# Kernel tuning notes

Hardware: AMD Instinct MI355X
Metric: run time of the kernel (lower is better)

The kernel has to match this reference:

```python
import math
import jax
import jax.numpy as jnp
from jax import lax


D_MODEL = 1024
BATCH = 2
SEQ = 16384
DEPTH = 4

GRID_W = 64
CTX_LEN = 256
N_MIXERS = 3
D_FF = 4 * D_MODEL
NORM_EPS = 1e-6

DN_K_HEADS = 8
DN_V_HEADS = 16
DN_HEAD_K = 128
DN_HEAD_V = 128
DN_GROUP = DN_V_HEADS // DN_K_HEADS
DN_K_DIM = DN_K_HEADS * DN_HEAD_K
DN_V_DIM = DN_V_HEADS * DN_HEAD_V
DN_QKV_DIM = 2 * DN_K_DIM + DN_V_DIM
DN_IN_DIM = DN_QKV_DIM + DN_V_DIM + 4 * DN_V_HEADS
SHORT_CONV = 5
DN_CHUNK = 64

GLA_HEADS = 4
GLA_K_DIM = D_MODEL // 2
GLA_V_DIM = D_MODEL
GLA_HEAD_K = GLA_K_DIM // GLA_HEADS
GLA_HEAD_V = GLA_V_DIM // GLA_HEADS
GLA_GATE_RANK = 16
GLA_GATE_NORMALIZER = 16.0
GLA_IN_DIM = 2 * GLA_K_DIM + 2 * GLA_V_DIM + 2 * GLA_GATE_RANK
GLA_CHUNK = 64

ATTN_Q_HEADS = 8
ATTN_KV_HEADS = 2
ATTN_HEAD_DIM = 128
ATTN_GROUP = ATTN_Q_HEADS // ATTN_KV_HEADS
ATTN_Q_DIM = ATTN_Q_HEADS * ATTN_HEAD_DIM
ATTN_KV_DIM = ATTN_KV_HEADS * ATTN_HEAD_DIM
ATTN_IN_DIM = ATTN_Q_DIM + 2 * ATTN_KV_DIM
Q_BLOCK = 128
ROPE_THETA = 10000.0


F32 = jnp.float32


def rms_norm(x, g):
    xf = x.astype(F32)
    y = xf * lax.rsqrt(jnp.mean(xf * xf, axis=-1, keepdims=True) + NORM_EPS)
    return (y * g.astype(F32)).astype(x.dtype)


def l2_normalize(x):
    xf = x.astype(F32)
    return xf * lax.rsqrt(jnp.sum(xf * xf, axis=-1, keepdims=True) + NORM_EPS)


def modulate(h, shift, scale):
    return h * (1.0 + scale) + shift


def squared_relu_ffn(h, w1, w2):
    return jnp.square(jax.nn.relu(h @ w1)) @ w2


def short_conv(u, w):
    n = u.shape[1]
    pad = SHORT_CONV // 2
    up = jnp.pad(u, ((0, 0), (pad, pad), (0, 0)))
    out = up[:, 0:n] * w[:, 0]
    for tap in range(1, SHORT_CONV):
        out = out + up[:, tap:tap + n] * w[:, tap]
    return out


def to_chunks(t, chunk):
    b, h, n = t.shape[:3]
    t = t.reshape((b, h, n // chunk, chunk) + t.shape[3:])
    return jnp.moveaxis(t, 2, 0)


def from_chunks(t):
    t = jnp.moveaxis(t, 0, 2)
    b, h, nc, chunk = t.shape[:4]
    return t.reshape((b, h, nc * chunk) + t.shape[4:])


def time_flip(t):
    return jnp.flip(t, axis=2)


def identity(t):
    return t


def axial_rope_tables(n_rows):
    row = jnp.repeat(jnp.arange(n_rows), GRID_W).astype(F32)
    col = jnp.tile(jnp.arange(GRID_W), n_rows).astype(F32)
    axis_dim = ATTN_HEAD_DIM // 2
    inv_freq = jnp.power(ROPE_THETA, -jnp.arange(0, axis_dim, 2, dtype=F32) / axis_dim)
    ang_row = row[:, None] * inv_freq
    ang_col = col[:, None] * inv_freq
    return jnp.cos(ang_row), jnp.sin(ang_row), jnp.cos(ang_col), jnp.sin(ang_col)


def rotate_pairs(x, cos, sin):
    x1, x2 = jnp.split(x, 2, axis=-1)
    cs, sn = cos[:, None, :], sin[:, None, :]
    return jnp.concatenate([x1 * cs - x2 * sn, x1 * sn + x2 * cs], axis=-1)


def apply_axial_rope(x, tables):
    cos_r, sin_r, cos_c, sin_c = tables
    xf = x.astype(F32)
    half = ATTN_HEAD_DIM // 2
    y = jnp.concatenate([rotate_pairs(xf[..., :half], cos_r, sin_r),
                         rotate_pairs(xf[..., half:], cos_c, sin_c)], axis=-1)
    return y.astype(x.dtype)


def gated_delta_rule(q, k, v, g, beta, state):
    c = DN_CHUNK
    tri = jnp.tril(jnp.ones((c, c), dtype=bool))
    strict = jnp.tril(jnp.ones((c, c), dtype=bool), -1)
    eye = jnp.eye(c, dtype=F32)

    def step(s, xs):
        qc, kc, vc, gc, bc = xs
        qc = jnp.repeat(qc, DN_GROUP, axis=1)
        kc = jnp.repeat(kc, DN_GROUP, axis=1)
        gcum = jnp.cumsum(gc, axis=-1)
        decay = jnp.exp(jnp.where(tri, gcum[..., :, None] - gcum[..., None, :], -jnp.inf))
        kk = jnp.einsum('bhid,bhjd->bhij', kc, kc)
        m = jnp.where(strict, bc[..., :, None] * kk * decay, 0.0)
        rhs = jnp.concatenate([vc * bc[..., None], kc * (bc * jnp.exp(gcum))[..., None]], axis=-1)
        sol = lax.linalg.triangular_solve(eye + m, rhs, left_side=True, lower=True, unit_diagonal=True)
        u, w = sol[..., :DN_HEAD_V], sol[..., DN_HEAD_V:]
        v_new = u - jnp.einsum('bhid,bhdv->bhiv', w, s)
        a_qk = jnp.einsum('bhid,bhjd->bhij', qc, kc) * decay
        o = (jnp.einsum('bhid,bhdv->bhiv', qc * jnp.exp(gcum)[..., None], s)
             + jnp.einsum('bhij,bhjv->bhiv', a_qk, v_new))
        tail = jnp.exp(gcum[..., -1:] - gcum)
        s = (s * jnp.exp(gcum[..., -1])[..., None, None]
             + jnp.einsum('bhjd,bhjv->bhdv', kc * tail[..., None], v_new))
        return s, o

    xs = (to_chunks(q, c), to_chunks(k, c), to_chunks(v, c), to_chunks(g, c), to_chunks(beta, c))
    state, o = lax.scan(step, state, xs)
    return from_chunks(o), state


def gla_rule(q, k, v, gk, state):
    c = GLA_CHUNK
    tri = jnp.tril(jnp.ones((c, c), dtype=bool))[:, :, None]

    def step(s, xs):
        qc, kc, vc, gc = xs
        bcum = jnp.cumsum(gc, axis=-2)
        rel = jnp.exp(jnp.where(tri, bcum[..., :, None, :] - bcum[..., None, :, :], -jnp.inf))
        a_qk = jnp.einsum('bhid,bhjd,bhijd->bhij', qc, kc, rel)
        o = (jnp.einsum('bhij,bhjv->bhiv', a_qk, vc)
             + jnp.einsum('bhid,bhdv->bhiv', qc * jnp.exp(bcum), s))
        last = bcum[..., -1:, :]
        s = (s * jnp.exp(last[..., 0, :])[..., None]
             + jnp.einsum('bhjd,bhjv->bhdv', kc * jnp.exp(last - bcum), vc))
        return s, o

    xs = (to_chunks(q, c), to_chunks(k, c), to_chunks(v, c), to_chunks(gk, c))
    state, o = lax.scan(step, state, xs)
    return from_chunks(o), state


def deltanet_mixer(hx, hc, w_in, conv_w, a_log, dt_bias, norm_g, w_out, with_ctx_out):
    def project(h):
        bsz, n, _ = h.shape
        p = h @ w_in
        qkv = jax.nn.silu(short_conv(p[..., :DN_QKV_DIM], conv_w))
        z = p[..., DN_QKV_DIM:DN_QKV_DIM + DN_V_DIM]
        ab = p[..., DN_QKV_DIM + DN_V_DIM:].astype(F32)
        q = l2_normalize(qkv[..., :DN_K_DIM].reshape(bsz, n, DN_K_HEADS, DN_HEAD_K)) * DN_HEAD_K ** -0.5
        k = l2_normalize(qkv[..., DN_K_DIM:2 * DN_K_DIM].reshape(bsz, n, DN_K_HEADS, DN_HEAD_K))
        v = qkv[..., 2 * DN_K_DIM:].reshape(bsz, n, DN_V_HEADS, DN_HEAD_V).astype(F32)
        a = ab[..., :2 * DN_V_HEADS].reshape(bsz, n, 2, DN_V_HEADS)
        b = ab[..., 2 * DN_V_HEADS:].reshape(bsz, n, 2, DN_V_HEADS)
        g = -jnp.exp(a_log.astype(F32)) * jax.nn.softplus(a + dt_bias.astype(F32))
        beta = jax.nn.sigmoid(b)
        return (jnp.swapaxes(q, 1, 2), jnp.swapaxes(k, 1, 2), jnp.swapaxes(v, 1, 2),
                jnp.moveaxis(g, 1, -1), jnp.moveaxis(beta, 1, -1), z)

    qx, kx, vx, gx, bx, zx = project(hx)
    qc, kc, vc, gc, bc, zc = project(hc)
    bsz = hx.shape[0]
    out_x, out_c = [], []
    for d in range(2):
        flip = time_flip if d == 1 else identity
        state0 = jnp.zeros((bsz, DN_V_HEADS, DN_HEAD_K, DN_HEAD_V), F32)
        oc, state_c = gated_delta_rule(flip(qc), flip(kc), flip(vc), flip(gc[:, d]), flip(bc[:, d]), state0)
        ox, _ = gated_delta_rule(flip(qx), flip(kx), flip(vx), flip(gx[:, d]), flip(bx[:, d]), state_c)
        out_x.append(flip(ox))
        out_c.append(flip(oc))

    def readout(o, z):
        bsz_, n = z.shape[:2]
        o = rms_norm(jnp.swapaxes(o, 1, 2), norm_g)
        o = o * jax.nn.silu(z.reshape(bsz_, n, DN_V_HEADS, DN_HEAD_V).astype(F32))
        return o.reshape(bsz_, n, DN_V_DIM).astype(z.dtype) @ w_out

    yx = readout(out_x[0] + out_x[1], zx)
    yc = readout(out_c[0] + out_c[1], zc) if with_ctx_out else None
    return yx, yc


def gla_mixer(hx, hc, w_in, gate_w2, gate_b2, norm_g, w_out, with_ctx_out):
    def project(h):
        bsz, n, _ = h.shape
        p = h @ w_in
        q = p[..., :GLA_K_DIM].reshape(bsz, n, GLA_HEADS, GLA_HEAD_K).astype(F32) * GLA_HEAD_K ** -0.5
        k = p[..., GLA_K_DIM:2 * GLA_K_DIM].reshape(bsz, n, GLA_HEADS, GLA_HEAD_K).astype(F32)
        v = p[..., 2 * GLA_K_DIM:2 * GLA_K_DIM + GLA_V_DIM].reshape(bsz, n, GLA_HEADS, GLA_HEAD_V).astype(F32)
        gate = p[..., 2 * GLA_K_DIM + GLA_V_DIM:2 * GLA_K_DIM + 2 * GLA_V_DIM]
        low = p[..., 2 * GLA_K_DIM + 2 * GLA_V_DIM:].reshape(bsz, n, 2, GLA_GATE_RANK)
        logits = jnp.einsum('btdr,drk->btdk', low, gate_w2) + gate_b2
        gk = jax.nn.log_sigmoid(logits.astype(F32)) / GLA_GATE_NORMALIZER
        gk = gk.reshape(bsz, n, 2, GLA_HEADS, GLA_HEAD_K).transpose(0, 2, 3, 1, 4)
        return jnp.swapaxes(q, 1, 2), jnp.swapaxes(k, 1, 2), jnp.swapaxes(v, 1, 2), gk, gate

    qx, kx, vx, gx, zx = project(hx)
    qc, kc, vc, gc, zc = project(hc)
    bsz = hx.shape[0]
    out_x, out_c = [], []
    for d in range(2):
        flip = time_flip if d == 1 else identity
        state0 = jnp.zeros((bsz, GLA_HEADS, GLA_HEAD_K, GLA_HEAD_V), F32)
        oc, state_c = gla_rule(flip(qc), flip(kc), flip(vc), flip(gc[:, d]), state0)
        ox, _ = gla_rule(flip(qx), flip(kx), flip(vx), flip(gx[:, d]), state_c)
        out_x.append(flip(ox))
        out_c.append(flip(oc))

    def readout(o, z):
        bsz_, n = z.shape[:2]
        o = rms_norm(jnp.swapaxes(o, 1, 2), norm_g)
        o = o * jax.nn.silu(z.reshape(bsz_, n, GLA_HEADS, GLA_HEAD_V).astype(F32))
        return o.reshape(bsz_, n, GLA_V_DIM).astype(z.dtype) @ w_out

    yx = readout(out_x[0] + out_x[1], zx)
    yc = readout(out_c[0] + out_c[1], zc) if with_ctx_out else None
    return yx, yc


def attention_mixer(hx, hc, w_in, q_norm_g, k_norm_g, w_out, rope, with_ctx_out):
    def project(h):
        bsz, n, _ = h.shape
# ... rest of the reference not shown
```

## Files before the change

kernel.hip:

```cpp
#include <hip/hip_runtime.h>
#include <hip/hip_bf16.h>
#include <hip/hip_cooperative_groups.h>
#include <cstdio>
#include <cstdint>
namespace cg = cooperative_groups;
__device__ __forceinline__ int opaque_tid() { int t = threadIdx.x; asm volatile("" : "+v"(t)); return t; }
namespace pg8 {
#define PG8_LAS __attribute__((address_space(3)))
typedef unsigned short bf16_t;
typedef short bf16x8 __attribute__((ext_vector_type(8)));
typedef float f32x4 __attribute__((ext_vector_type(4)));
typedef unsigned u32x4 __attribute__((ext_vector_type(4)));
constexpr int BM = 256, BK = 64, HALF = 128, HTB = HALF * BK * 2  , STAGE_BYTES = 8 * HTB, NXCD = 8, WGM = 8;

__host__ __device__ __forceinline__ int lds_byte(int r, int c) { const int st = (r >> 4) * 2 + (c >> 5), rr = r & 15, cc = c & 31, ob = rr * 64 + cc * 2; return st * 1024 + (ob ^ (((ob >> 9) & 1) << 5)); }
__host__ __device__ __forceinline__ void stage_rc(int b, int& R, int& C) { const int st = b / 1024, sb = b % 1024, swz = sb ^ (((sb >> 9) & 1) << 5); R = (st >> 1) * 16 + swz / 64; C = (st & 1) * 32 + (swz % 64) / 2; }
__host__ __device__ __forceinline__ int perm32(int rho) { const int n = rho >> 4, i = rho & 15; return 8 * (i >> 2) + 4 * n + (i & 3); }

struct Unit { int pm, pn; };
struct Gemm { const bf16_t* A; const bf16_t* Bt; int M, N, K; };

struct StaticOrder {
    int nM, nN, nwg, G, c;
    __host__ __device__ void init(int M, int N, int G_, int c_) { nM = M / BM; nN = N / BM; nwg = nM * nN; G = G_; c = c_; }
    __host__ __device__ bool next(int i, Unit& u) const {
        const long L = (long)i * G + c; if (L >= nwg) return false;
        int wgid = (int)L; { const int q = nwg / NXCD, r = nwg % NXCD, xcd = wgid % NXCD, off = wgid / NXCD; wgid = (xcd < r ? xcd * (q + 1) : r * (q + 1) + (xcd - r) * q) + off; }
        const int nig = WGM * nN, gid = wgid / nig, fm = gid * WGM, gsz = (nM - fm) < WGM ? (nM - fm) : WGM;
        u.pm = fm + ((wgid % nig) % gsz); u.pn = (wgid % nig) / gsz; return true;
    }
    __device__ __forceinline__ void a_ready(const Unit&) const {}
    __device__ __forceinline__ void done(const Unit&) const {}
};

__device__ __forceinline__ unsigned cvt_pk_bf16(float lo, float hi) { unsigned r; asm volatile("v_cvt_pk_bf16_f32 %0, %1, %2" : "=v"(r) : "v"(lo), "v"(hi)); return r; }
typedef float f32x2 __attribute__((ext_vector_type(2)));
typedef float f32x2_t __attribute__((ext_vector_type(2))); typedef __bf16 bf16x2_t __attribute__((ext_vector_type(2)));
__device__ __forceinline__ unsigned cvtpk_s(float lo, float hi) { f32x2_t v = {lo, hi}; bf16x2_t b = __builtin_convertvector(v, bf16x2_t); return __builtin_bit_cast(unsigned, b); }
__device__ __forceinline__ float bf_lo(unsigned w) { return __builtin_bit_cast(float, w << 16); }
__device__ __forceinline__ float bf_hi(unsigned w) { return __builtin_bit_cast(float, w & 0xffff0000u); }
__device__ __forceinline__ float silu_f(float z) { return z / (1.f + __expf(-z)); }
struct Epi {
    static constexpr bool PERM = true, AFTER_DRAIN = false;
    int mode;
    bf16_t* O; int ldc;
    int tail_pn; float* F; int ldf, nf;
    bf16_t* halo;
    const float* rstd; const float* ng;
    const float* src_lat; const float* src_ctx; float* dst_lat; float* dst_ctx; const float* mod; int gidx;
    __device__ __forceinline__ void operator()(const f32x4 (&acc)[2][2][4][2], const Unit& u, int wr, int wc, int fr, int fq) const {
        const int row0 = u.pm * BM + wr * 64 + fr; const int col0 = u.pn * BM + wc * 32 + 8 * fq;
        if (mode <= 1) {
            if (u.pn == tail_pn) {
                const int c0 = wc * 32 + 8 * fq;
#pragma unroll
                for (int ai = 0; ai < 2; ++ai)
#pragma unroll
                    for (int m = 0; m < 4; ++m)
#pragma unroll
                        for (int bj = 0; bj < 2; ++bj) { const int cc = c0 + bj * HALF;
                            if (cc < nf) { float* p = F + (size_t)(row0 + ai * HALF + m * 16) * ldf + cc; *(f32x4*)p = acc[ai][bj][m][0]; *(f32x4*)(p + 4) = acc[ai][bj][m][1]; } }
            } else {
#pragma unroll
                for (int ai = 0; ai < 2; ++ai)
#pragma unroll
                    for (int m = 0; m < 4; ++m) { bf16_t* rowp = O + (size_t)(row0 + ai * HALF + m * 16) * ldc + col0;
#pragma unroll
                        for (int bj = 0; bj < 2; ++bj) { f32x4 v0 = acc[ai][bj][m][0], v1 = acc[ai][bj][m][1];
                            if (mode == 1) {
#pragma unroll
                                for (int e = 0; e < 4; ++e) { float a = fmaxf(v0[e], 0.f), b = fmaxf(v1[e], 0.f); v0[e] = a * a; v1[e] = b * b; } }
                            u32x4 w; w.x = cvtpk_s(v0[0], v0[1]); w.y = cvtpk_s(v0[2], v0[3]); w.z = cvtpk_s(v1[0], v1[1]); w.w = cvtpk_s(v1[2], v1[3]);
                            *(u32x4*)(rowp + bj * HALF) = w;
                            if (halo && ((m == 0 && fr < 2) || (m == 3 && fr >= 14))) { const int row = row0 + ai * HALF + m * 16; const int j = m == 0 ? fr : fr - 12;
                                *(u32x4*)(halo + ((size_t)(row >> 6) * 4 + j) * ldc + col0 + bj * HALF) = w; } } }
            }
        } else if (mode == 2) {
            const f32x4 g0 = *(const f32x4*)(ng + (col0 & 127)), g1 = *(const f32x4*)(ng + (col0 & 127) + 4);
#pragma unroll
            for (int ai = 0; ai < 2; ++ai)
#pragma unroll
                for (int m = 0; m < 4; ++m) { const int row = row0 + ai * HALF + m * 16; bf16_t* rowp = O + (size_t)row * ldc + col0;
#pragma unroll
                    for (int bj = 0; bj < 2; ++bj) { const float rs = rstd[(size_t)row * 16 + ((col0 + bj * HALF) >> 7)];
                        const u32x4 ov = *(const u32x4*)(rowp + bj * HALF); const f32x4 z0 = acc[ai][bj][m][0], z1 = acc[ai][bj][m][1];
                        float r[8];
                        r[0] = bf_lo(ov.x) * rs * g0[0] * silu_f(z0[0]); r[1] = bf_hi(ov.x) * rs * g0[1] * silu_f(z0[1]);
                        r[2] = bf_lo(ov.y) * rs * g0[2] * silu_f(z0[2]); r[3] = bf_hi(ov.y) * rs * g0[3] * silu_f(z0[3]);
                        r[4] = bf_lo(ov.z) * rs * g1[0] * silu_f(z1[0]); r[5] = bf_hi(ov.z) * rs * g1[1] * silu_f(z1[1]);
                        r[6] = bf_lo(ov.w) * rs * g1[2] * silu_f(z1[2]); r[7] = bf_hi(ov.w) * rs * g1[3] * silu_f(z1[3]);
                        u32x4 w; w.x = cvtpk_s(r[0], r[1]); w.y = cvtpk_s(r[2], r[3]); w.z = cvtpk_s(r[4], r[5]); w.w = cvtpk_s(r[6], r[7]);
                        *(u32x4*)(rowp + bj * HALF) = w; } }
        } else {
            const int mi = u.pm < 64 ? 0 : (u.pm < 128 ? 1 : 2);
            const float* gate = mod + (size_t)mi * 6144 + (size_t)gidx * 1024;
            const bool lat = u.pm < 128;
            const float* sb = lat ? src_lat : src_ctx - (size_t)32768 * 1024; float* db = lat ? dst_lat : dst_ctx - (size_t)32768 * 1024;
#pragma unroll
            for (int bj = 0; bj < 2; ++bj)
#pragma unroll
                for (int n = 0; n < 2; ++n) { const int c = col0 + bj * HALF + 4 * n; const f32x4 gv = *(const f32x4*)(gate + c);
#pragma unroll
                    for (int ai = 0; ai < 2; ++ai)
#pragma unroll
                        for (int m = 0; m < 4; ++m) { const size_t off = (size_t)(row0 + ai * HALF + m * 16) * 1024 + c;
                            const f32x4 s = *(const f32x4*)(sb + off); *(f32x4*)(db + off) = s + gv * acc[ai][bj][m][n]; } }
        }
    }
};
template <class Epi, class Sched, bool ALIGN_EPI = false, bool SP2 = false>
__device__ __forceinline__ void gemm_phase(PG8_LAS unsigned char* lds, const Gemm g, const Sched& S, const Epi& E) {
    const int tid = opaque_tid(), wid = __builtin_amdgcn_readfirstlane(tid >> 6), lane = tid & 63, wr = wid >> 2, wc = wid & 3, fr = lane & 15, fq = lane >> 4;
    const int K = g.K, nt = K / BK;
    unsigned voffA[2], voffB[2];
#pragma unroll
    for (int i = 0; i < 2; ++i) { int R, C; stage_rc(tid * 16 + i * 8192, R, C); const int Rb = Epi::PERM ? ((R & ~31) + perm32(R & 31)) : R;
        voffA[i] = (unsigned)(R * K + C) * 2u; voffB[i] = (unsigned)(Rb * K + C) * 2u; }
    const size_t kstep = (size_t)(BK * 2);
    const size_t hstep = (size_t)HALF * K * 2;
    const size_t tstep = 2 * hstep;
    const unsigned ldsw = (unsigned)wid * 1024u;
    const int aoff = lds_byte(wr * 64 + fr, fq * 8), boff = lds_byte(wc * 32 + fr, fq * 8);
#define PG8_SA(b, h) (((b) * 2 + (h)) * HTB)
#define PG8_SB(b, h) ((4 + (b) * 2 + (h)) * HTB)
#define PG8_STAGE(bufoff, gbase, voff) do { _Pragma("unroll") for (int _i = 0; _i < 2; ++_i) \
        __builtin_amdgcn_global_load_lds((const unsigned*)((const char*)(gbase) + (voff)[_i]), (PG8_LAS unsigned*)(lds + (bufoff) + ldsw + _i * 8192), 16, 0, 0); } while (0)
#define PG8_LDA(dst, b, h) do { _Pragma("unroll") for (int m = 0; m < 4; ++m) _Pragma("unroll") for (int k = 0; k < 2; ++k) dst[m][k] = *(const PG8_LAS bf16x8*)(lds + PG8_SA(b, h) + aoff + m * 2048 + k * 1024); } while (0)
#define PG8_LDB(dst, b, h) do { _Pragma("unroll") for (int n = 0; n < 2; ++n) _Pragma("unroll") for (int k = 0; k < 2; ++k) dst[n][k] = *(const PG8_LAS bf16x8*)(lds + PG8_SB(b, h) + boff + n * 2048 + k * 1024); } while (0)
#define PG8_MMA(ai, bj, At, Bt) do { __builtin_amdgcn_s_setprio(1); _Pragma("unroll") for (int m = 0; m < 4; ++m) _Pragma("unroll") for (int n = 0; n < 2; ++n) _Pragma("unroll") for (int k = 0; k < 2; ++k) \
        acc[ai][bj][m][n] = __builtin_amdgcn_mfma_f32_16x16x32_bf16(Bt[n][k], At[m][k], acc[ai][bj][m][n], 0, 0, 0); __builtin_amdgcn_s_setprio(0); } while (0)
#define PG8_WAIT_V(n) asm volatile("s_waitcnt vmcnt(" #n ")" ::: "memory")
#define PG8_WAIT_L(n) asm volatile("s_waitcnt lgkmcnt(" #n ")" ::: "memory")
#define PG8_BAR __builtin_amdgcn_s_barrier()
#define PG8_SCHED __builtin_amdgcn_sched_barrier(0)
    Unit cur, nxt; int ui = 0;
    if (!S.next(0, cur)) return;
    f32x4 acc[2][2][4][2];
#pragma unroll
    for (int a = 0; a < 2; ++a)
#pragma unroll
        for (int b = 0; b < 2; ++b)
#pragma unroll
            for (int m = 0; m < 4; ++m)
#pragma unroll
                for (int n = 0; n < 2; ++n) acc[a][b][m][n] = (f32x4){0.f, 0.f, 0.f, 0.f};
    bf16x8 At[4][2], B0[2][2], B1[2][2];
    const char* cA = (const char*)g.A + (size_t)cur.pm * tstep; const char* cB = (const char*)g.Bt + (size_t)cur.pn * tstep;
    S.a_ready(cur);
    if constexpr (SP2) {
        PG8_STAGE(PG8_SB(0, 0), cB, voffB); PG8_STAGE(PG8_SB(0, 1), cB + hstep, voffB); PG8_STAGE(PG8_SA(0, 0), cA, voffA); PG8_STAGE(PG8_SA(0, 1), cA + hstep, voffA);
        if (wr == 1) PG8_BAR;
        PG8_WAIT_V(2); PG8_BAR;
        PG8_STAGE(PG8_SB(1, 0), cB + kstep, voffB); PG8_STAGE(PG8_SA(1, 0), cA + kstep, voffA); PG8_STAGE(PG8_SB(1, 1), cB + hstep + kstep, voffB);
        PG8_WAIT_V(6); PG8_BAR;
    } else {
        PG8_STAGE(PG8_SB(0, 0), cB, voffB); PG8_STAGE(PG8_SA(0, 0), cA, voffA); PG8_STAGE(PG8_SB(0, 1), cB + hstep, voffB); PG8_STAGE(PG8_SA(0, 1), cA + hstep, voffA);
        if (wr == 1) PG8_BAR;
        PG8_WAIT_V(4); PG8_BAR;
        PG8_STAGE(PG8_SB(1, 0), cB + kstep, voffB); PG8_STAGE(PG8_SA(1, 0), cA + kstep, voffA); PG8_STAGE(PG8_SB(1, 1), cB + hstep + kstep, voffB);
        PG8_WAIT_V(6); PG8_BAR;
    }
    for (;;) {
        const bool has_next = S.next(ui + 1, nxt);
        const char* nA = has_next ? (const char*)g.A + (size_t)nxt.pm * tstep : cA; const char* nB = has_next ? (const char*)g.Bt + (size_t)nxt.pn * tstep : cB;
        for (int t = 0; t < nt; t += 2) {
            const bool last = (t == nt - 2);
            const char* a1 = cA + (size_t)(t + 1) * kstep;
            const char* a2 = last ? nA : cA + (size_t)(t + 2) * kstep; const char* b2 = last ? nB : cB + (size_t)(t + 2) * kstep;
            const char* a3 = a2 + kstep; const char* b3 = b2 + kstep;
            if (last && has_next) S.a_ready(nxt);
            if constexpr (SP2) {
            PG8_LDB(B0, 0, 0); PG8_LDB(B1, 0, 1); PG8_SCHED; PG8_LDA(At, 0, 0); PG8_STAGE(PG8_SA(1, 1), a1 + hstep, voffA);
            PG8_WAIT_V(8); PG8_WAIT_L(0); PG8_BAR; PG8_MMA(0, 0, At, B0); PG8_MMA(0, 1, At, B1); PG8_BAR; PG8_SCHED;
            PG8_LDA(At, 0, 1); PG8_STAGE(PG8_SB(0, 0), b2, voffB); PG8_STAGE(PG8_SB(0, 1), b2 + hstep, voffB); PG8_STAGE(PG8_SA(0, 0), a2, voffA);
            PG8_WAIT_V(8); PG8_WAIT_L(0); PG8_BAR; PG8_MMA(1, 0, At, B0); PG8_MMA(1, 1, At, B1); PG8_BAR; PG8_SCHED;
            PG8_LDB(B0, 1, 0); PG8_LDB(B1, 1, 1); PG8_SCHED; PG8_LDA(At, 1, 0); PG8_STAGE(PG8_SA(0, 1), a2 + hstep, voffA);
            PG8_WAIT_V(8); PG8_WAIT_L(0); PG8_BAR; PG8_MMA(0, 0, At, B0); PG8_MMA(0, 1, At, B1); PG8_BAR; PG8_SCHED;
            PG8_LDA(At, 1, 1); PG8_STAGE(PG8_SB(1, 0), b3, voffB); PG8_STAGE(PG8_SB(1, 1), b3 + hstep, voffB); PG8_STAGE(PG8_SA(1, 0), a3, voffA);
            PG8_WAIT_V(8); PG8_WAIT_L(0); PG8_BAR; PG8_MMA(1, 0, At, B0); PG8_MMA(1, 1, At, B1); PG8_BAR; PG8_SCHED;
            } else {
            PG8_LDB(B0, 0, 0); PG8_SCHED; PG8_LDA(At, 0, 0); PG8_STAGE(PG8_SA(1, 1), a1 + hstep, voffA);
            PG8_WAIT_L(8); PG8_BAR; PG8_WAIT_L(0); PG8_MMA(0, 0, At, B0); PG8_BAR; PG8_SCHED;
            PG8_LDB(B1, 0, 1); PG8_STAGE(PG8_SB(0, 0), b2, voffB);
            PG8_BAR; PG8_WAIT_L(0); PG8_MMA(0, 1, At, B1); PG8_BAR;
            PG8_LDA(At, 0, 1); PG8_STAGE(PG8_SA(0, 0), a2, voffA);
            PG8_BAR; PG8_WAIT_L(0); PG8_MMA(1, 0, At, B0); PG8_BAR; PG8_SCHED;
            PG8_STAGE(PG8_SB(0, 1), b2 + hstep, voffB);
            PG8_WAIT_V(6); PG8_BAR; PG8_MMA(1, 1, At, B1); PG8_BAR;
            PG8_LDB(B0, 1, 0); PG8_SCHED; PG8_LDA(At, 1, 0); PG8_STAGE(PG8_SA(0, 1), a2 + hstep, voffA);
            PG8_WAIT_L(8); PG8_BAR; PG8_WAIT_L(0); PG8_MMA(0, 0, At, B0); PG8_BAR; PG8_SCHED;
            PG8_LDB(B1, 1, 1); PG8_STAGE(PG8_SB(1, 0), b3, voffB);
            PG8_BAR; PG8_WAIT_L(0); PG8_MMA(0, 1, At, B1); PG8_BAR;
            PG8_LDA(At, 1, 1); PG8_STAGE(PG8_SA(1, 0), a3, voffA);
            PG8_BAR; PG8_WAIT_L(0); PG8_MMA(1, 0, At, B0); PG8_BAR; PG8_SCHED;
            PG8_STAGE(PG8_SB(1, 1), b3 + hstep, voffB);
            PG8_WAIT_V(6); PG8_BAR; PG8_MMA(1, 1, At, B1); PG8_BAR;
            }
        }
        if constexpr (ALIGN_EPI) { if (wr == 0) PG8_BAR; }
        if constexpr (!Epi::AFTER_DRAIN) { E(acc, cur, wr, wc, fr, fq); S.done(cur); }
        if (!has_next) break;
#pragma unroll
        for (int a = 0; a < 2; ++a)
#pragma unroll
            for (int b = 0; b < 2; ++b)
#pragma unroll
                for (int m = 0; m < 4; ++m)
#pragma unroll
                    for (int n = 0; n < 2; ++n) acc[a][b][m][n] = (f32x4){0.f, 0.f, 0.f, 0.f};
        cur = nxt; cA = nA; cB = nB; ++ui;
        if constexpr (ALIGN_EPI) { if (wr == 1) PG8_BAR; }
    }
    PG8_WAIT_V(0);
    if constexpr (!ALIGN_EPI) { if (wr == 0) PG8_BAR; }
    PG8_BAR;
    if constexpr (Epi::AFTER_DRAIN) { E.fused(acc, cur, wr, wc, fr, fq, lds, wid, lane); S.done(cur); }
#undef PG8_SA
// ... 160 lines not shown
typedef float f32x4 __attribute__((ext_vector_type(4)));
typedef float f32x16 __attribute__((ext_vector_type(16)));
typedef unsigned u32x4 __attribute__((ext_vector_type(4)));
typedef unsigned u32x2 __attribute__((ext_vector_type(2)));
using pg8::cvtpk_s; using pg8::bf_lo; using pg8::bf_hi; using pg8::silu_f;

constexpr int DM = 1024, SEQ = 16384, CTXL = 256, NLAT = 2 * SEQ, MROWS = NLAT + 2 * CTXL, DFF = 4096;
constexpr float EPS = 1e-6f;
constexpr size_t MiB = 1u << 20;
constexpr size_t WS_BAR = 512 * 1024, WS_BAR_BYTES = 16384;
constexpr size_t WS_MOD = 0, WS_CTX = 1 * MiB, WS_WT = 4 * MiB, WS_H = 41 * MiB, WS_AB = 106 * MiB, WS_RSTD = 115 * MiB, WS_P = 118 * MiB, WS_O = 378 * MiB, WS_END = 508 * MiB;
constexpr size_t WT_A = WS_WT, WT_Z = WS_WT + 9 * MiB, WT_O = WS_WT + 13 * MiB, WT_1 = WS_WT + 17 * MiB, WT_2 = WS_WT + 25 * MiB;
constexpr size_t WS_QM = 313 * MiB, WS_KM = 378 * MiB, WS_OGLA = 443 * MiB, WS_AQ = 41 * MiB, WS_EL = 74 * MiB;
constexpr size_t WS_SEND = 77 * MiB, WS_DSUM = 93 * MiB;
constexpr size_t WS_TP = 4 * MiB, WS_HALO = 378 * MiB;
constexpr size_t WS_QR = 216 * MiB, WS_KR = 281 * MiB, WS_VR = 298 * MiB;
constexpr int SKV = SEQ + CTXL;
constexpr int LDS_BYTES = 155648;
enum { OP_MOD, OP_PREP, OP_GEMM_IN, OP_DNSCAN, OP_DNREDO, OP_GEMM_Z, OP_GEMM_OUT, OP_NORM2, OP_FFN1, OP_FFN2, OP_GLAPREP, OP_GLASCAN, OP_GLAGATE, OP_QKROPE, OP_ATTN, OP_DNHALO, OP_DNCONV, OP_DNT, OP_GLASTATE };

struct Args { const float* in[25]; float* out; unsigned char* ws; int ph_lo, ph_hi; };

__device__ __forceinline__ float wave_sum(float v) {
#pragma unroll
    for (int o = 1; o < 64; o <<= 1) v += __shfl_xor(v, o);
    return v;
}
__device__ __forceinline__ float softplus_f(float x) { return x > 20.f ? x : log1pf(__expf(x)); }
__device__ __forceinline__ float logsigmoid_f(float x) { return fminf(x, 0.f) - log1pf(__expf(-fabsf(x))); }
__device__ __forceinline__ bf16_t f2bf(float f) { return (bf16_t)(cvtpk_s(f, 0.f) & 0xffffu); }
__device__ __forceinline__ float bf2f(bf16_t v) { return __builtin_bit_cast(float, (unsigned)v << 16); }

__device__ __forceinline__ void transpose_item(const float* W, int ldw, int c0, int ncols, int K, bf16_t* WT, int row_off, LAS float* scr, int item, int lane) {
    const int nblk = ncols / 32, kb = item / nblk, nb = item % nblk, k0 = 64 * kb, n0 = 32 * nb;
    {
        const int kr = lane >> 3, n4 = 4 * (lane & 7); f32x4 v[8];
#pragma unroll
        for (int i = 0; i < 8; ++i) v[i] = *(const f32x4*)(W + (size_t)(k0 + kr + 8 * i) * ldw + c0 + n0 + n4);
#pragma unroll
        for (int i = 0; i < 8; ++i) { LAS float* d = scr + (kr + 8 * i) * 33 + n4; d[0] = v[i][0]; d[1] = v[i][1]; d[2] = v[i][2]; d[3] = v[i][3]; }
    }
    asm volatile("s_waitcnt lgkmcnt(0)" ::: "memory");
    const int c = lane & 7;
#pragma unroll
    for (int j = 0; j < 4; ++j) { const int n = (lane >> 3) + 8 * j; const LAS float* s = scr + (8 * c) * 33 + n;
        u32x4 o; o.x = cvtpk_s(s[0 * 33], s[1 * 33]); o.y = cvtpk_s(s[2 * 33], s[3 * 33]); o.z = cvtpk_s(s[4 * 33], s[5 * 33]); o.w = cvtpk_s(s[6 * 33], s[7 * 33]);
        *(u32x4*)(WT + (size_t)(row_off + n0 + n) * K + k0 + 8 * c) = o; }
    asm volatile("s_waitcnt lgkmcnt(0)" ::: "memory");
}
__device__ __forceinline__ void transpose_mat(const float* W, int ldw, int c0, int ncols, int K, bf16_t* WT, int row_off, LAS float* scr, int gw, int NGW, int lane) {
    const int nitems = (K / 64) * (ncols / 32);
    for (int it = gw; it < nitems; it += NGW) transpose_item(W, ldw, c0, ncols, K, WT, row_off, scr, it, lane);
}
__device__ __forceinline__ void normmod_rows(const float* xl, const float* xc, const float* g, const float* modl, int sidx, bf16_t* H, int gw, int NGW, int lane) {
    for (int row0 = gw; row0 < MROWS; row0 += 2 * NGW) {
        const int row1 = row0 + NGW; const bool has1 = row1 < MROWS; const int rows[2] = {row0, has1 ? row1 : row0};
        f32x4 v[2][4]; float ss[2] = {0.f, 0.f};
#pragma unroll
        for (int q = 0; q < 2; ++q) { const int row = rows[q]; const float* xr = row < NLAT ? xl + (size_t)row * DM : xc + (size_t)(row - NLAT) * DM;
#pragma unroll
            for (int j = 0; j < 4; ++j) v[q][j] = *(const f32x4*)(xr + 4 * lane + 256 * j); }
#pragma unroll
        for (int q = 0; q < 2; ++q)
#pragma unroll
            for (int j = 0; j < 4; ++j) ss[q] += (v[q][j][0] * v[q][j][0] + v[q][j][1] * v[q][j][1]) + (v[q][j][2] * v[q][j][2] + v[q][j][3] * v[q][j][3]);
#pragma unroll
        for (int q = 0; q < 2; ++q) {
            if (q == 1 && !has1) break;
            const int row = rows[q]; const int mi = row < SEQ ? 0 : (row < NLAT ? 1 : 2);
            const float* sh = modl + (size_t)mi * 6144 + (size_t)sidx * 1024; const float* sc = sh + 1024;
            const float rinv = rsqrtf(wave_sum(ss[q]) * (1.f / DM) + EPS);
#pragma unroll
            for (int j = 0; j < 4; ++j) { const int c = 4 * lane + 256 * j; const f32x4 gg = *(const f32x4*)(g + c), s1 = *(const f32x4*)(sc + c), s0 = *(const f32x4*)(sh + c);
                f32x4 y;
#pragma unroll
                for (int e = 0; e < 4; ++e) y[e] = v[q][j][e] * rinv * gg[e] * (1.f + s1[e]) + s0[e];
                u32x2 w; w.x = cvtpk_s(y[0], y[1]); w.y = cvtpk_s(y[2], y[3]); *(u32x2*)(H + (size_t)row * DM + c) = w; }
        }
    }
}
#define BAR_LDS() do { asm volatile("s_waitcnt lgkmcnt(0)" ::: "memory"); __builtin_amdgcn_s_barrier(); asm volatile("" ::: "memory"); } while (0)
__device__ __forceinline__ int crow(int x, int h) { return (x & 3) + 8 * (x >> 2) + 4 * h; }
#define MFMA32(a, b, c) __builtin_amdgcn_mfma_f32_32x32x16_bf16((a), (b), (c), 0, 0, 0)
__device__ __forceinline__ bf16x8 frag_nat(const LAS bf16_t* img, int LD, int row, int ks, int h) { return *(const LAS bf16x8*)(img + row * LD + 16 * ks + 8 * h); }
__device__ __forceinline__ bf16x8 frag_perm(const LAS bf16_t* img, int LD, int row, int ks, int h) {
    const s16x4 lo = *(const LAS s16x4*)(img + row * LD + 16 * ks + 4 * h), hi = *(const LAS s16x4*)(img + row * LD + 16 * ks + 8 + 4 * h);
    return __builtin_shufflevector(lo, hi, 0, 1, 2, 3, 4, 5, 6, 7);
}
__device__ __forceinline__ s16x4 tr4(const LAS bf16_t* p) { return __builtin_bit_cast(s16x4, __builtin_amdgcn_ds_read_tr16_b64_v4i16((LAS s16x4*)p)); }
__device__ __forceinline__ bf16x8 frag_tr(const LAS bf16_t* img, int LD, int m0, int ks, int lane) {
    const int i16 = lane & 15, q = i16 >> 2, p = i16 & 3, blk = (lane >> 4) & 1, h = lane >> 5;
    const LAS bf16_t* a = img + (16 * ks + 4 * h + q) * LD + m0 + 16 * blk + 4 * p;
    const s16x4 lo = tr4(a), hi = tr4(a + 8 * LD);
    return __builtin_shufflevector(lo, hi, 0, 1, 2, 3, 4, 5, 6, 7);
}
__device__ __forceinline__ bf16x8 pack_step(const f32x16& x, int s) {
    u32x4 p; p.x = cvtpk_s(x[8 * s + 0], x[8 * s + 1]); p.y = cvtpk_s(x[8 * s + 2], x[8 * s + 3]); p.z = cvtpk_s(x[8 * s + 4], x[8 * s + 5]); p.w = cvtpk_s(x[8 * s + 6], x[8 * s + 7]);
    return __builtin_bit_cast(bf16x8, p);
}
__device__ __forceinline__ void dn_halo_phase(const bf16_t* P, bf16_t* HALO, int G) {
    const int tid = opaque_tid();
    for (size_t e = (size_t)blockIdx.x * 512 + tid; e < (size_t)520 * 4 * 512; e += (size_t)G * 512) {
        const int c = (int)(e & 511), j = (int)((e >> 9) & 3), rb = (int)(e >> 11);
        const int row = rb * 64 + (j < 2 ? j : 60 + j);
        ((u32x4*)(HALO + ((size_t)rb * 4 + j) * 4096))[c] = ((const u32x4*)(P + (size_t)row * 4096))[c];
    }
}
__device__ __forceinline__ void unpack8(const u32x4 v, float (&f)[8]) { f[0] = bf_lo(v.x); f[1] = bf_hi(v.x); f[2] = bf_lo(v.y); f[3] = bf_hi(v.y); f[4] = bf_lo(v.z); f[5] = bf_hi(v.z); f[6] = bf_lo(v.w); f[7] = bf_hi(v.w); }
__device__ __forceinline__ void dn_conv_phase(bf16_t* P, const bf16_t* HALO, const float* conv_w, int G) {
    const int tid = opaque_tid(), col0 = 8 * tid;
    float cw[8][5];
#pragma unroll
    for (int c = 0; c < 8; ++c)
#pragma unroll
// ... 854 lines not shown
    const float* ada_w = args.in[4]; const float* ada_b = args.in[5]; const float* norm_mix_g = args.in[6]; const float* norm_ffn_g = args.in[7];
    const float* ffn_w1 = args.in[8]; const float* ffn_w2 = args.in[9];
    float* MOD = (float*)(ws + WS_MOD); float* CTXC = (float*)(ws + WS_CTX); bf16_t* H = (bf16_t*)(ws + WS_H); float* ABF = (float*)(ws + WS_AB); float* RSTD = (float*)(ws + WS_RSTD);
    bf16_t* PB = (bf16_t*)(ws + WS_P); float* out = args.out;

    for (int ph = args.ph_lo; ph < args.ph_hi; ++ph) {
        int layer, op; decode_phase(ph, layer, op);
        const int mix = layer % 3, slot = layer / 3;
        const float* modl = MOD + (size_t)layer * 3 * 6144;
        const float* xl = layer == 0 ? x_in : out; const float* xc = layer == 0 ? ctx_in : CTXC;
        if (op == OP_MOD) {
            const int tid = opaque_tid(), lane = tid & 63, wave = __builtin_amdgcn_readfirstlane(tid >> 6); const int gw = blockIdx.x * 8 + wave; (void)lane; (void)gw; (void)tid;
            LAS float* sl = (LAS float*)lds; LAS float* red = sl + 3 * 1024;
            for (int e = tid; e < 3 * 1024; e += 512) { const float v = e < 2048 ? c_in[e] : cctx_in[e - 2048]; sl[e] = silu_f(v); }
            __syncthreads();
            for (int item = blockIdx.x; item < 4 * 96; item += G) {
                const int ly = item / 96, col = (item % 96) * 64 + lane;
                const float* wp = ada_w + ((size_t)ly * 1024 + 128 * wave) * 6144 + col;
                float a0 = 0.f, a1 = 0.f, a2 = 0.f;
#pragma unroll 8
                for (int k = 0; k < 128; ++k) { const float wv = wp[(size_t)k * 6144]; const int kk = 128 * wave + k; a0 += sl[kk] * wv; a1 += sl[1024 + kk] * wv; a2 += sl[2048 + kk] * wv; }
                red[(wave * 3 + 0) * 64 + lane] = a0; red[(wave * 3 + 1) * 64 + lane] = a1; red[(wave * 3 + 2) * 64 + lane] = a2;
                __syncthreads();
                if (tid < 192) { const int m = tid >> 6; float s = ada_b[(size_t)ly * 6144 + col];
#pragma unroll
                    for (int w2 = 0; w2 < 8; ++w2) s += red[(w2 * 3 + m) * 64 + lane];
                    MOD[((size_t)ly * 3 + m) * 6144 + col] = s; }
                __syncthreads();
            }
        } else if (op == OP_PREP) {
            const int tid = opaque_tid(), lane = tid & 63, wave = __builtin_amdgcn_readfirstlane(tid >> 6); const int gw = blockIdx.x * 8 + wave; (void)lane; (void)gw; (void)tid;
            LAS float* scr = (LAS float*)(lds + wave * 16384);
            unsigned z0 = 0u; asm volatile("" : "+v"(z0)); const u32x4 zv = (u32x4){z0, z0, z0, z0};
            bf16_t* wtA = (bf16_t*)(ws + WT_A); bf16_t* wtZ = (bf16_t*)(ws + WT_Z); bf16_t* wtO = (bf16_t*)(ws + WT_O); bf16_t* wt1 = (bf16_t*)(ws + WT_1); bf16_t* wt2 = (bf16_t*)(ws + WT_2);
            if (mix == 0) {
                const float* w_in = args.in[10] + (size_t)slot * 1024 * 6208; const float* w_out = args.in[15] + (size_t)slot * 2048 * 1024;
                transpose_mat(w_in, 6208, 0, 4096, 1024, wtA, 0, scr, gw, NGW, lane);
                transpose_mat(w_in, 6208, 6144, 64, 1024, wtA, 4096, scr, gw, NGW, lane);
                for (size_t e = (size_t)blockIdx.x * 512 + tid; e < (size_t)192 * 1024 * 2 / 16; e += (size_t)G * 512) ((u32x4*)(wtA + (size_t)4160 * 1024))[e] = zv;
            } else if (mix == 1) {
                const float* w_in = args.in[16]; const float* w_out = args.in[20];
                transpose_mat(w_in, 3104, 0, 3104, 1024, wtA, 0, scr, gw, NGW, lane);
                for (size_t e = (size_t)blockIdx.x * 512 + tid; e < (size_t)224 * 1024 * 2 / 16; e += (size_t)G * 512) ((u32x4*)(wtA + (size_t)3104 * 1024))[e] = zv;
                transpose_mat(w_out, 1024, 0, 1024, 1024, wtO, 0, scr, gw, NGW, lane);
            } else {
                const float* w_in = args.in[21]; const float* w_out = args.in[24];
                transpose_mat(w_in, 1536, 0, 1536, 1024, wtA, 0, scr, gw, NGW, lane);
                transpose_mat(w_out, 1024, 0, 1024, 1024, wtO, 0, scr, gw, NGW, lane);
            }
            if (mix != 0) {
                transpose_mat(ffn_w1 + (size_t)layer * 1024 * 4096, 4096, 0, 4096, 1024, wt1, 0, scr, gw, NGW, lane);
                transpose_mat(ffn_w2 + (size_t)layer * 4096 * 1024, 1024, 0, 1024, 4096, wt2, 0, scr, gw, NGW, lane);
            }
            normmod_rows(xl, xc, norm_mix_g + (size_t)layer * 1024, modl, 0, H, gw, NGW, lane);
        } else if (op == OP_DNREDO) {
            const int tid = opaque_tid(), lane = tid & 63, wave = __builtin_amdgcn_readfirstlane(tid >> 6); const int gw = blockIdx.x * 8 + wave; (void)lane; (void)gw; (void)tid;
            LAS float* scr = (LAS float*)(lds + wave * 16384);
            const float* w_in = args.in[10] + (size_t)slot * 1024 * 6208; const float* w_out = args.in[15] + (size_t)slot * 2048 * 1024;
            transpose_mat(w_in, 6208, 4096, 2048, 1024, (bf16_t*)(ws + WT_Z), 0, scr, gw, NGW, lane);
            transpose_mat(w_out, 1024, 0, 1024, 2048, (bf16_t*)(ws + WT_O), 0, scr, gw, NGW, lane);
            transpose_mat(ffn_w1 + (size_t)layer * 1024 * 4096, 4096, 0, 4096, 1024, (bf16_t*)(ws + WT_1), 0, scr, gw, NGW, lane);
            transpose_mat(ffn_w2 + (size_t)layer * 4096 * 1024, 1024, 0, 1024, 4096, (bf16_t*)(ws + WT_2), 0, scr, gw, NGW, lane);
            normmod_rows(xl, xc, norm_mix_g + (size_t)layer * 1024, modl, 0, H, gw, NGW, lane);
            const bf16_t* OB = (const bf16_t*)(ws + WS_O);
            for (int row = gw; row < MROWS; row += NGW) {
                const u32x4* p = (const u32x4*)(OB + (size_t)row * 2048 + 32 * lane); float ss = 0.f;
#pragma unroll
                for (int v = 0; v < 4; ++v) { const u32x4 q = p[v]; const float a0 = bf_lo(q.x), a1 = bf_hi(q.x), a2 = bf_lo(q.y), a3 = bf_hi(q.y), a4 = bf_lo(q.z), a5 = bf_hi(q.z), a6 = bf_lo(q.w), a7 = bf_hi(q.w);
                    ss += (a0 * a0 + a1 * a1) + (a2 * a2 + a3 * a3) + (a4 * a4 + a5 * a5) + (a6 * a6 + a7 * a7); }
                ss += __shfl_xor(ss, 1); ss += __shfl_xor(ss, 2);
                if ((lane & 3) == 0) RSTD[(size_t)row * 16 + (lane >> 2)] = rsqrtf(ss * (1.f / 128.f) + EPS);
            }
        } else if (op == OP_DNHALO) {
            dn_halo_phase(PB, (bf16_t*)(ws + WS_HALO), G);
        } else if (op == OP_DNCONV) {
            dn_conv_phase(PB, (const bf16_t*)(ws + WS_HALO), args.in[11] + (size_t)slot * 4096 * 5, G);
        } else if (op == OP_DNT) {
            dn_t_phase(lds, PB, ABF, (bf16_t*)(ws + WS_TP), args.in[12] + (size_t)slot * 32, args.in[13] + (size_t)slot * 32, G);
            {
                unsigned z0 = 0u; asm volatile("" : "+v"(z0)); const u32x4 zv = (u32x4){z0, z0, z0, z0}; u32x4* zp = (u32x4*)(ws + WS_O);
                for (size_t e = (size_t)blockIdx.x * 512 + opaque_tid(); e < (size_t)MROWS * 2048 * 2 / 16; e += (size_t)G * 512) zp[e] = zv;
            }
        } else if (op == OP_NORM2) {
            const int tid = opaque_tid(), lane = tid & 63, wave = __builtin_amdgcn_readfirstlane(tid >> 6); const int gw = blockIdx.x * 8 + wave; (void)lane; (void)gw; (void)tid;
            normmod_rows(out, CTXC, norm_ffn_g + (size_t)layer * 1024, modl, 3, H, gw, NGW, lane);
        } else if (op == OP_GEMM_IN || op == OP_GEMM_Z || op == OP_GEMM_OUT || op == OP_FFN1 || op == OP_FFN2) {
            pg8::Gemm g; pg8::Epi E;
            E.mode = 0; E.O = PB; E.ldc = 4096; E.tail_pn = -1; E.halo = nullptr; E.F = ABF; E.ldf = 64; E.nf = 64; E.rstd = RSTD; E.ng = args.in[14] + (size_t)slot * 128;
            E.src_lat = xl; E.src_ctx = xc; E.dst_lat = out; E.dst_ctx = CTXC; E.mod = modl; E.gidx = 2;
            g.M = (layer == 3 && op != OP_GEMM_IN) ? NLAT : MROWS; g.A = H; g.K = 1024;
            bf16_t* OBUF = (bf16_t*)(ws + (mix == 1 ? WS_OGLA : WS_O));
            if (op == OP_GEMM_IN) {
                g.Bt = (const bf16_t*)(ws + WT_A);
                if (mix == 0) { g.N = 4352; E.ldc = 4096; E.tail_pn = 16; E.ldf = 64; E.nf = 64; E.halo = (bf16_t*)(ws + WS_HALO); }
                else if (mix == 1) { g.N = 3328; E.ldc = 3072; E.tail_pn = 12; E.ldf = 32; E.nf = 32; }
                else { g.N = 1536; E.ldc = 1536; }
            } else if (op == OP_GEMM_Z) {
                g.Bt = (const bf16_t*)(ws + WT_Z); g.N = 2048; E.mode = 2; E.O = OBUF; E.ldc = 2048;
            } else if (op == OP_GEMM_OUT) {
                g.A = OBUF; g.K = mix == 0 ? 2048 : 1024; g.Bt = (const bf16_t*)(ws + WT_O); g.N = 1024; E.mode = 3; E.gidx = 2;
            } else if (op == OP_FFN1) {
                g.Bt = (const bf16_t*)(ws + WT_1); g.N = 4096; E.mode = 1; E.ldc = 4096;
            } else {
                g.A = PB; g.K = 4096; g.Bt = (const bf16_t*)(ws + WT_2); g.N = 1024; E.mode = 3; E.gidx = 5; E.src_lat = out; E.src_ctx = CTXC;
            }
            pg8::StaticOrder S; S.init(g.M, g.N, G, (int)blockIdx.x);
#ifndef NO_GEMM
            pg8::gemm_phase<pg8::Epi, pg8::StaticOrder, true, true>(lds, g, S, E);
#endif
        } else if (op == OP_DNSCAN) {
#ifndef NO_DN
            if (DN_VARIANT && (ph & 1) == 0) dn_scan3<DN_VARIANT>(lds, PB, ABF, (const bf16_t*)(ws + WS_TP), (bf16_t*)(ws + WS_O)); else dn_scan3<0>(lds, PB, ABF, (const bf16_t*)(ws + WS_TP), (bf16_t*)(ws + WS_O));
#endif
        } else if (op == OP_GLAPREP) {
            gla_prep_phase(lds, PB, ABF, args.in[17], args.in[18], (bf16_t*)(ws + WS_QM), (bf16_t*)(ws + WS_KM), (bf16_t*)(ws + WS_AQ), (float*)(ws + WS_EL), G);
        } else if (op == OP_GLASTATE) {
            gla_scan3<0>(lds, PB, (const bf16_t*)(ws + WS_QM), (const bf16_t*)(ws + WS_KM), (const bf16_t*)(ws + WS_AQ), (const float*)(ws + WS_EL), (bf16_t*)(ws + WS_OGLA), (float*)(ws + WS_SEND), (float*)(ws + WS_DSUM));
        } else if (op == OP_GLASCAN) {
#ifndef NO_GLA
            gla_scan3<1>(lds, PB, (const bf16_t*)(ws + WS_QM), (const bf16_t*)(ws + WS_KM), (const bf16_t*)(ws + WS_AQ), (const float*)(ws + WS_EL), (bf16_t*)(ws + WS_OGLA), (float*)(ws + WS_SEND), (float*)(ws + WS_DSUM));
#endif
        } else if (op == OP_GLAGATE) {
            const int tid = opaque_tid(), lane = tid & 63, wave = __builtin_amdgcn_readfirstlane(tid >> 6); const int gw = blockIdx.x * 8 + wave; (void)lane; (void)gw; (void)tid;
            bf16_t* OB = (bf16_t*)(ws + WS_OGLA); const float* ng = args.in[19];
            for (int row = gw; row < MROWS; row += NGW) {
                u32x4* p = (u32x4*)(OB + (size_t)row * 1024 + 16 * lane); const u32x4* gp = (const u32x4*)(PB + (size_t)row * 3072 + 2048 + 16 * lane); const u32x4* pb2 = (const u32x4*)(PB + (size_t)row * 3072 + 16 * lane);
                float o[16], z[16]; float ss = 0.f;
#pragma unroll
                for (int v = 0; v < 2; ++v) { const u32x4 q = p[v], gq = gp[v], q2 = pb2[v];
                    o[8 * v + 0] = bf_lo(q.x) + bf_lo(q2.x); o[8 * v + 1] = bf_hi(q.x) + bf_hi(q2.x); o[8 * v + 2] = bf_lo(q.y) + bf_lo(q2.y); o[8 * v + 3] = bf_hi(q.y) + bf_hi(q2.y); o[8 * v + 4] = bf_lo(q.z) + bf_lo(q2.z); o[8 * v + 5] = bf_hi(q.z) + bf_hi(q2.z); o[8 * v + 6] = bf_lo(q.w) + bf_lo(q2.w); o[8 * v + 7] = bf_hi(q.w) + bf_hi(q2.w);
                    z[8 * v + 0] = bf_lo(gq.x); z[8 * v + 1] = bf_hi(gq.x); z[8 * v + 2] = bf_lo(gq.y); z[8 * v + 3] = bf_hi(gq.y); z[8 * v + 4] = bf_lo(gq.z); z[8 * v + 5] = bf_hi(gq.z); z[8 * v + 6] = bf_lo(gq.w); z[8 * v + 7] = bf_hi(gq.w); }
#pragma unroll
                for (int e = 0; e < 16; ++e) ss += o[e] * o[e];
                ss += __shfl_xor(ss, 1); ss += __shfl_xor(ss, 2); ss += __shfl_xor(ss, 4); ss += __shfl_xor(ss, 8);
                const float rs = rsqrtf(ss * (1.f / 256.f) + EPS); const int cb = (16 * lane) & 255;
#pragma unroll
                for (int v = 0; v < 2; ++v) { float rr[8];
#pragma unroll
                    for (int e = 0; e < 8; ++e) rr[e] = o[8 * v + e] * rs * ng[cb + 8 * v + e] * silu_f(z[8 * v + e]);
                    u32x4 wv; wv.x = cvtpk_s(rr[0], rr[1]); wv.y = cvtpk_s(rr[2], rr[3]); wv.z = cvtpk_s(rr[4], rr[5]); wv.w = cvtpk_s(rr[6], rr[7]); p[v] = wv; }
            }
        } else if (op == OP_QKROPE) {
            const int tid = opaque_tid(), lane = tid & 63, wave = __builtin_amdgcn_readfirstlane(tid >> 6); const int gw = blockIdx.x * 8 + wave; (void)lane; (void)gw; (void)tid;
            bf16_t* QR = (bf16_t*)(ws + WS_QR); bf16_t* KR = (bf16_t*)(ws + WS_KR); bf16_t* VR = (bf16_t*)(ws + WS_VR);
            const float* qg = args.in[22]; const float* kg = args.in[23];
            const int hf = lane >> 5, j = lane & 31, e1 = 64 * hf + j, e2 = e1 + 32;
            const float inv_freq = exp2f(-(float)(2 * j) * (1.f / 64.f) * 13.287712379549449f);
            const float gq1 = qg[e1], gq2 = qg[e2], gk1 = kg[e1], gk2 = kg[e2];
            for (int rowa = gw; rowa < MROWS; rowa += 2 * NGW) {
                float x1[2][10], x2[2][10]; unsigned short va[2][4]; int rws[2]; rws[0] = rowa; rws[1] = rowa + NGW < MROWS ? rowa + NGW : rowa;
#pragma unroll
                for (int q = 0; q < 2; ++q) { const bf16_t* pr = PB + (size_t)rws[q] * 1536;
#pragma unroll
                    for (int hd = 0; hd < 10; ++hd) { x1[q][hd] = bf2f(pr[hd * 128 + e1]); x2[q][hd] = bf2f(pr[hd * 128 + e2]); }
                    va[q][0] = pr[1280 + e1]; va[q][1] = pr[1280 + e2]; va[q][2] = pr[1408 + e1]; va[q][3] = pr[1408 + e2]; }
#pragma unroll
                for (int q = 0; q < 2; ++q) {
                    if (q == 1 && rowa + NGW >= MROWS) break;
                    const int row = rws[q];
// ... 65 lines not shown
```

Measured before the change: 11.30 ms.

## Split-K the context rows of output and FFN2 GEMMs, reduce partials in norm

For the mode-3 residual GEMMs (mixer output and FFN2) in layers 0-2, the 512 context rows are now split four ways along K. Each slice writes fp32 partial sums to a scratch buffer instead of doing the gated residual update. The following norm+modulate phase sums the four partials, applies the gate, writes the updated context, and then normalizes. This is meant to fix load imbalance and tail waves from the small context tile count, at the cost of extra fp32 partial traffic and more complex scheduling.

Measured after the change: 11.18 ms. Within noise of the previous version (-1.1%).

```diff
diff --git a/kernel.hip b/kernel.hip
--- a/kernel.hip
+++ b/kernel.hip
@@ -17,17 +17,23 @@
 __host__ __device__ __forceinline__ void stage_rc(int b, int& R, int& C) { const int st = b / 1024, sb = b % 1024, swz = sb ^ (((sb >> 9) & 1) << 5); R = (st >> 1) * 16 + swz / 64; C = (st & 1) * 32 + (swz % 64) / 2; }
 __host__ __device__ __forceinline__ int perm32(int rho) { const int n = rho >> 4, i = rho & 15; return 8 * (i >> 2) + 4 * n + (i & 3); }
 
-struct Unit { int pm, pn; };
+struct Unit { int pm, pn, k0, nt; };
 struct Gemm { const bf16_t* A; const bf16_t* Bt; int M, N, K; };
 
 struct StaticOrder {
-    int nM, nN, nwg, G, c;
-    __host__ __device__ void init(int M, int N, int G_, int c_) { nM = M / BM; nN = N / BM; nwg = nM * nN; G = G_; c = c_; }
+    int nM, nN, nwg, G, c, ntf, NS, nMc;
+    __host__ __device__ void init(int M, int N, int G_, int c_, int ntf_, int NS_ = 1, int nMc_ = 0) { nM = M / BM; nN = N / BM; nwg = nM * nN; G = G_; c = c_; ntf = ntf_; NS = NS_; nMc = nMc_; }
     __host__ __device__ bool next(int i, Unit& u) const {
-        const long L = (long)i * G + c; if (L >= nwg) return false;
-        int wgid = (int)L; { const int q = nwg / NXCD, r = nwg % NXCD, xcd = wgid % NXCD, off = wgid / NXCD; wgid = (xcd < r ? xcd * (q + 1) : r * (q + 1) + (xcd - r) * q) + off; }
-        const int nig = WGM * nN, gid = wgid / nig, fm = gid * WGM, gsz = (nM - fm) < WGM ? (nM - fm) : WGM;
-        u.pm = fm + ((wgid % nig) % gsz); u.pn = (wgid % nig) / gsz; return true;
+        const long L = (long)i * G + c;
+        if (L >= (long)nwg + (long)nMc * nN * NS) return false;
+        int pm, pn, k0 = 0, ntu = ntf;
+        if (L >= nwg) { const int s_ = (int)(L - nwg), sl = s_ % NS, rest = s_ / NS; pn = rest % nN; pm = nM + rest / nN; ntu = ntf / NS; k0 = sl * ntu; }
+        else {
+            int wgid = (int)L; { const int q = nwg / NXCD, r = nwg % NXCD, xcd = wgid % NXCD, off = wgid / NXCD; wgid = (xcd < r ? xcd * (q + 1) : r * (q + 1) + (xcd - r) * q) + off; }
+            const int nig = WGM * nN, gid = wgid / nig, fm = gid * WGM, gsz = (nM - fm) < WGM ? (nM - fm) : WGM;
+            pm = fm + ((wgid % nig) % gsz); pn = (wgid % nig) / gsz;
+        }
+        u.pm = pm; u.pn = pn; u.k0 = k0; u.nt = ntu; return true;
     }
     __device__ __forceinline__ void a_ready(const Unit&) const {}
     __device__ __forceinline__ void done(const Unit&) const {}
@@ -48,8 +54,19 @@
     bf16_t* halo;
     const float* rstd; const float* ng;
     const float* src_lat; const float* src_ctx; float* dst_lat; float* dst_ctx; const float* mod; int gidx;
+    float* part; int ntf;
     __device__ __forceinline__ void operator()(const f32x4 (&acc)[2][2][4][2], const Unit& u, int wr, int wc, int fr, int fq) const {
         const int row0 = u.pm * BM + wr * 64 + fr; const int col0 = u.pn * BM + wc * 32 + 8 * fq;
+        if (mode == 3 && u.nt != ntf) {
+            float* pb = part + ((size_t)(u.k0 / u.nt) * 512 - 32768) * 1024;
+#pragma unroll
+            for (int ai = 0; ai < 2; ++ai)
+#pragma unroll
+                for (int m = 0; m < 4; ++m)
+#pragma unroll
+                    for (int bj = 0; bj < 2; ++bj) { float* p = pb + (size_t)(row0 + ai * HALF + m * 16) * 1024 + col0 + bj * HALF; *(f32x4*)p = acc[ai][bj][m][0]; *(f32x4*)(p + 4) = acc[ai][bj][m][1]; }
+            return;
+        }
         if (mode <= 1) {
             if (u.pn == tail_pn) {
                 const int c0 = wc * 32 + 8 * fq;
@@ -111,7 +128,7 @@
 template <class Epi, class Sched, bool ALIGN_EPI = false, bool SP2 = false>
 __device__ __forceinline__ void gemm_phase(PG8_LAS unsigned char* lds, const Gemm g, const Sched& S, const Epi& E) {
     const int tid = opaque_tid(), wid = __builtin_amdgcn_readfirstlane(tid >> 6), lane = tid & 63, wr = wid >> 2, wc = wid & 3, fr = lane & 15, fq = lane >> 4;
-    const int K = g.K, nt = K / BK;
+    const int K = g.K;
     unsigned voffA[2], voffB[2];
 #pragma unroll
     for (int i = 0; i < 2; ++i) { int R, C; stage_rc(tid * 16 + i * 8192, R, C); const int Rb = Epi::PERM ? ((R & ~31) + perm32(R & 31)) : R;
@@ -145,7 +162,7 @@
 #pragma unroll
                 for (int n = 0; n < 2; ++n) acc[a][b][m][n] = (f32x4){0.f, 0.f, 0.f, 0.f};
     bf16x8 At[4][2], B0[2][2], B1[2][2];
-    const char* cA = (const char*)g.A + (size_t)cur.pm * tstep; const char* cB = (const char*)g.Bt + (size_t)cur.pn * tstep;
+    const char* cA = (const char*)g.A + (size_t)cur.pm * tstep + (size_t)cur.k0 * kstep; const char* cB = (const char*)g.Bt + (size_t)cur.pn * tstep + (size_t)cur.k0 * kstep;
     S.a_ready(cur);
     if constexpr (SP2) {
         PG8_STAGE(PG8_SB(0, 0), cB, voffB); PG8_STAGE(PG8_SB(0, 1), cB + hstep, voffB); PG8_STAGE(PG8_SA(0, 0), cA, voffA); PG8_STAGE(PG8_SA(0, 1), cA + hstep, voffA);
@@ -162,7 +179,8 @@
     }
     for (;;) {
         const bool has_next = S.next(ui + 1, nxt);
-        const char* nA = has_next ? (const char*)g.A + (size_t)nxt.pm * tstep : cA; const char* nB = has_next ? (const char*)g.Bt + (size_t)nxt.pn * tstep : cB;
+        const char* nA = has_next ? (const char*)g.A + (size_t)nxt.pm * tstep + (size_t)nxt.k0 * kstep : cA; const char* nB = has_next ? (const char*)g.Bt + (size_t)nxt.pn * tstep + (size_t)nxt.k0 * kstep : cB;
+        const int nt = cur.nt;
         for (int t = 0; t < nt; t += 2) {
             const bool last = (t == nt - 2);
             const char* a1 = cA + (size_t)(t + 1) * kstep;
@@ -429,14 +447,22 @@
     const int nitems = (K / 64) * (ncols / 32);
     for (int it = gw; it < nitems; it += NGW) transpose_item(W, ldw, c0, ncols, K, WT, row_off, scr, it, lane);
 }
-__device__ __forceinline__ void normmod_rows(const float* xl, const float* xc, const float* g, const float* modl, int sidx, bf16_t* H, int gw, int NGW, int lane) {
+__device__ __forceinline__ void normmod_rows(const float* xl, const float* xc, const float* g, const float* modl, int sidx, bf16_t* H, int gw, int NGW, int lane,
+                                             const float* part = nullptr, const float* pgate = nullptr, float* ctx_dst = nullptr) {
     for (int row0 = gw; row0 < MROWS; row0 += 2 * NGW) {
         const int row1 = row0 + NGW; const bool has1 = row1 < MROWS; const int rows[2] = {row0, has1 ? row1 : row0};
         f32x4 v[2][4]; float ss[2] = {0.f, 0.f};
 #pragma unroll
         for (int q = 0; q < 2; ++q) { const int row = rows[q]; const float* xr = row < NLAT ? xl + (size_t)row * DM : xc + (size_t)(row - NLAT) * DM;
 #pragma unroll
-            for (int j = 0; j < 4; ++j) v[q][j] = *(const f32x4*)(xr + 4 * lane + 256 * j); }
+            for (int j = 0; j < 4; ++j) v[q][j] = *(const f32x4*)(xr + 4 * lane + 256 * j);
+            if (part && row >= NLAT) {
+#pragma unroll
+                for (int j = 0; j < 4; ++j) { const int c = 4 * lane + 256 * j; const size_t po = (size_t)(row - NLAT) * 1024 + c;
+                    const f32x4 ps = (*(const f32x4*)(part + po) + *(const f32x4*)(part + po + (size_t)512 * 1024)) + (*(const f32x4*)(part + po + (size_t)2 * 512 * 1024) + *(const f32x4*)(part + po + (size_t)3 * 512 * 1024));
+                    v[q][j] = v[q][j] + *(const f32x4*)(pgate + c) * ps;
+                    if (!(q == 1 && !has1)) *(f32x4*)(ctx_dst + (size_t)(row - NLAT) * 1024 + c) = v[q][j]; }
+            } }
 #pragma unroll
         for (int q = 0; q < 2; ++q)
 #pragma unroll
@@ -1397,7 +1423,8 @@
                 transpose_mat(ffn_w1 + (size_t)layer * 1024 * 4096, 4096, 0, 4096, 1024, wt1, 0, scr, gw, NGW, lane);
                 transpose_mat(ffn_w2 + (size_t)layer * 4096 * 1024, 1024, 0, 1024, 4096, wt2, 0, scr, gw, NGW, lane);
             }
-            normmod_rows(xl, xc, norm_mix_g + (size_t)layer * 1024, modl, 0, H, gw, NGW, lane);
+            if (layer >= 1) normmod_rows(xl, xc, norm_mix_g + (size_t)layer * 1024, modl, 0, H, gw, NGW, lane, ABF, MOD + ((size_t)(layer - 1) * 3 + 2) * 6144 + 5 * 1024, CTXC);
+            else normmod_rows(xl, xc, norm_mix_g + (size_t)layer * 1024, modl, 0, H, gw, NGW, lane);
         } else if (op == OP_DNREDO) {
             const int tid = opaque_tid(), lane = tid & 63, wave = __builtin_amdgcn_readfirstlane(tid >> 6); const int gw = blockIdx.x * 8 + wave; (void)lane; (void)gw; (void)tid;
             LAS float* scr = (LAS float*)(lds + wave * 16384);
@@ -1428,7 +1455,8 @@
             }
         } else if (op == OP_NORM2) {
             const int tid = opaque_tid(), lane = tid & 63, wave = __builtin_amdgcn_readfirstlane(tid >> 6); const int gw = blockIdx.x * 8 + wave; (void)lane; (void)gw; (void)tid;
-            normmod_rows(out, CTXC, norm_ffn_g + (size_t)layer * 1024, modl, 3, H, gw, NGW, lane);
+            if (layer < 3) normmod_rows(out, xc, norm_ffn_g + (size_t)layer * 1024, modl, 3, H, gw, NGW, lane, ABF, modl + (size_t)2 * 6144 + 2 * 1024, CTXC);
+            else normmod_rows(out, CTXC, norm_ffn_g + (size_t)layer * 1024, modl, 3, H, gw, NGW, lane);
         } else if (op == OP_GEMM_IN || op == OP_GEMM_Z || op == OP_GEMM_OUT || op == OP_FFN1 || op == OP_FFN2) {
             pg8::Gemm g; pg8::Epi E;
             E.mode = 0; E.O = PB; E.ldc = 4096; E.tail_pn = -1; E.halo = nullptr; E.F = ABF; E.ldf = 64; E.nf = 64; E.rstd = RSTD; E.ng = args.in[14] + (size_t)slot * 128;
@@ -1449,7 +1477,9 @@
             } else {
                 g.A = PB; g.K = 4096; g.Bt = (const bf16_t*)(ws + WT_2); g.N = 1024; E.mode = 3; E.gidx = 5; E.src_lat = out; E.src_ctx = CTXC;
             }
-            pg8::StaticOrder S; S.init(g.M, g.N, G, (int)blockIdx.x);
+            const bool splitc = (E.mode == 3 && layer < 3);
+            E.part = ABF; E.ntf = g.K / 64;
+            pg8::StaticOrder S; if (splitc) S.init(NLAT, g.N, G, (int)blockIdx.x, g.K / 64, 4, 2); else S.init(g.M, g.N, G, (int)blockIdx.x, g.K / 64);
 #ifndef NO_GEMM
             pg8::gemm_phase<pg8::Epi, pg8::StaticOrder, true, true>(lds, g, S, E);
 #endif
```
